# Kernel optimization log

Hardware: AMD Instinct MI355X
Metric: run time of the kernel (lower is better)

The kernel has to match this reference:

```python
"""One inference step of a 1-layer hybrid decoder trunk: parallel head groups (stick-breaking attention + gated linear attention) with adaLN conditioning, a squared-ReLU MLP and a final RMSNorm.

Inputs:
  x_prompt (BATCH, SEQ, D_MODEL), x_sample (DEC_BATCH, DEC_SEQ, D_MODEL)
  c_prompt (BATCH, D_MODEL), c_sample (DEC_BATCH, D_MODEL)  per-sequence conditioning
  cache_k, cache_v (DEPTH, N_PHYS, PAGE_SIZE, SB_HEADS, SB_HEAD_DIM)  paged stick-breaking K/V pool
  state_gla (DEPTH, DEC_BATCH, GLA_HEADS, GLA_KEY_DIM, GLA_VAL_DIM)  GLA recurrent state
  page_table (DEC_BATCH, N_PAGES) int32, N_PAGES = PAST_LEN // PAGE_SIZE
  weights (leading DEPTH axis per layer)
Returns the tuple:
  y_prompt (BATCH, SEQ, D_MODEL)
  y_sample (DEC_BATCH, DEC_SEQ, D_MODEL)
  k_prompt, v_prompt (DEPTH, BATCH, SEQ, SB_HEADS, SB_HEAD_DIM)   new K/V rows, positions 0..SEQ-1
  state_gla_prompt (DEPTH, BATCH, GLA_HEADS, GLA_KEY_DIM, GLA_VAL_DIM)   GLA state after SEQ tokens
  k_sample, v_sample (DEPTH, DEC_BATCH, DEC_SEQ, SB_HEADS, SB_HEAD_DIM)   new K/V rows, positions PAST_LEN..
  state_gla_sample (DEPTH, DEC_BATCH, GLA_HEADS, GLA_KEY_DIM, GLA_VAL_DIM)   GLA state after the new tokens
"""
import jax, jax.numpy as jnp
from jax import lax

D_MODEL = 1024
BATCH = 2
SEQ = 8192
DEPTH = 1
DEC_BATCH = 32
DEC_SEQ = 8
PAST_LEN = 8192
PAGE_SIZE = 128

SB_HEADS = 8
SB_HEAD_DIM = 64
SB_WIDTH = SB_HEADS * SB_HEAD_DIM
SB_BLOCK = 128
SB_BIAS_INIT = -6.0
GLA_HEADS = 4
GLA_KEY_DIM = 64
GLA_VAL_DIM = 128
GLA_QK_WIDTH = GLA_HEADS * GLA_KEY_DIM
GLA_V_WIDTH = GLA_HEADS * GLA_VAL_DIM
GLA_GATE_RANK = 16
GLA_GATE_TEMP = 16.0
GLA_CHUNK = 16
MIX_WIDTH = SB_WIDTH + GLA_V_WIDTH
D_FF = 4 * D_MODEL
NORM_EPS = 1e-6
IN_SPLITS = (SB_WIDTH, SB_WIDTH, SB_WIDTH, GLA_QK_WIDTH, GLA_QK_WIDTH, GLA_V_WIDTH, GLA_V_WIDTH, GLA_GATE_RANK)
IN_WIDTH = 3 * SB_WIDTH + 2 * GLA_QK_WIDTH + 2 * GLA_V_WIDTH + GLA_GATE_RANK


def rms_norm(x, gain):
    xf = x.astype(jnp.float32)
    y = xf * lax.rsqrt(jnp.mean(xf * xf, axis=-1, keepdims=True) + NORM_EPS)
    return (y * gain.astype(jnp.float32)).astype(x.dtype)


def split_columns(p):
    parts, start = [], 0
    for w in IN_SPLITS:
        parts.append(p[..., start:start + w])
        start += w
    return parts


def sb_block(q, k, v, q_pos, k_pos, bias):
    z = (jnp.einsum("bqhd,bkhd->bhqk", q, k).astype(jnp.float32) * (SB_HEAD_DIM ** -0.5)
         + bias.astype(jnp.float32)[None, :, None, None])
    causal = (k_pos[None, :] < q_pos[:, None])[None, None]
    log_stay = jnp.where(causal, jax.nn.log_sigmoid(-z), 0.0)
    log_after = lax.cumsum(log_stay, axis=3, reverse=True) - log_stay
    w = jnp.where(causal, jnp.exp(jax.nn.log_sigmoid(z) + log_after), 0.0)
    return jnp.einsum("bhqk,bkhd->bqhd", w.astype(v.dtype), v)


def stick_breaking_attention(q, k, v, q_offset, bias):
    B, Tq, H, Dh = q.shape
    Tk = k.shape[1]
    blk = SB_BLOCK if Tq % SB_BLOCK == 0 else Tq
    n = Tq // blk
    k_pos = jnp.arange(Tk, dtype=jnp.int32)
    q_pos = (q_offset + jnp.arange(Tq, dtype=jnp.int32)).reshape(n, blk)
    qb = q.reshape(B, n, blk, H, Dh).transpose(1, 0, 2, 3, 4)
    ob = lax.map(lambda a: sb_block(a[0], k, v, a[1], k_pos, bias), (qb, q_pos))
    return ob.transpose(1, 0, 2, 3, 4).reshape(B, Tq, H, Dh)


def gla_chunked(q, k, v, log_a, s0):
    B, T, H, DK = q.shape
    DV = v.shape[-1]
    C = GLA_CHUNK if T % GLA_CHUNK == 0 else T
    n = T // C

    def blocks(t):
        return t.astype(jnp.float32).reshape(B, n, C, H, t.shape[-1]).transpose(0, 3, 1, 2, 4)

    qc = blocks(q) * (DK ** -0.5)
    kc, vc, ac = blocks(k), blocks(v), blocks(log_a)
    b = jnp.cumsum(ac, axis=3)
    b_end = b[:, :, :, -1:, :]
    q_dec = qc * jnp.exp(b)
    k_inv = kc * jnp.exp(-b)
    tri = jnp.tril(jnp.ones((C, C), dtype=bool))
    scores = jnp.where(tri, jnp.einsum("bhncd,bhnsd->bhncs", q_dec, k_inv), 0.0)
    o_intra = jnp.einsum("bhncs,bhnsv->bhncv", scores, vc)
    ds = jnp.einsum("bhncd,bhncv->nbhdv", kc * jnp.exp(b_end - b), vc)
    decay = jnp.exp(b_end[:, :, :, 0, :]).transpose(2, 0, 1, 3)

    def step(s, inp):
        dec, d = inp
        return dec[..., None] * s + d, s

    s_final, s_start = lax.scan(step, s0.astype(jnp.float32), (decay, ds))
    o_inter = jnp.einsum("bhncd,nbhdv->bhncv", q_dec, s_start)
    o = (o_intra + o_inter).transpose(0, 2, 3, 1, 4).reshape(B, T, H, DV)
    return o.astype(v.dtype), s_final


def hybrid_layer(x, c, k_past, v_past, gla_s0, q_offset, w_ada, b_ada, g_mix, w_in, b_sb,
                 w_gla_gate, b_gla_gate, g_gla_out, w_out, g_ffn, w_up, w_down):
    B, T, _ = x.shape
    mod = jax.nn.silu(c) @ w_ada + b_ada
    sh1, sc1, ga1, sh2, sc2, ga2 = [m[:, None, :] for m in jnp.split(mod, 6, axis=-1)]
    h = rms_norm(x, g_mix) * (1.0 + sc1) + sh1
    q_sb, k_sb, v_sb, q_g, k_g, v_g, r_g, a_low = split_columns(h @ w_in)
    q_sb = q_sb.reshape(B, T, SB_HEADS, SB_HEAD_DIM)
    k_sb = k_sb.reshape(B, T, SB_HEADS, SB_HEAD_DIM)
    v_sb = v_sb.reshape(B, T, SB_HEADS, SB_HEAD_DIM)
    k_all = k_sb if k_past is None else jnp.concatenate([k_past, k_sb], axis=1)
    v_all = v_sb if v_past is None else jnp.concatenate([v_past, v_sb], axis=1)
    o_sb = stick_breaking_attention(q_sb, k_all, v_all, q_offset, b_sb).reshape(B, T, SB_WIDTH)
    log_a = jax.nn.log_sigmoid((a_low @ w_gla_gate + b_gla_gate).astype(jnp.float32)) / GLA_GATE_TEMP
    o_g, s_new = gla_chunked(q_g.reshape(B, T, GLA_HEADS, GLA_KEY_DIM),
                             k_g.reshape(B, T, GLA_HEADS, GLA_KEY_DIM),
                             v_g.reshape(B, T, GLA_HEADS, GLA_VAL_DIM),
                             log_a.reshape(B, T, GLA_HEADS, GLA_KEY_DIM), gla_s0)
    o_g = rms_norm(o_g, g_gla_out).reshape(B, T, GLA_V_WIDTH) * jax.nn.silu(r_g)
    x = x + ga1 * (jnp.concatenate([o_sb, o_g], axis=-1) @ w_out)
    h2 = rms_norm(x, g_ffn) * (1.0 + sc2) + sh2
    x = x + ga2 * (jnp.square(jax.nn.relu(h2 @ w_up)) @ w_down)
    return x, k_sb, v_sb, s_new


def setup_inputs(seed: int = 0) -> dict:
    key = jax.random.key(seed)
    ks = jax.random.split(key, 24)
    n_pages = PAST_LEN // PAGE_SIZE
    n_used = DEC_BATCH * n_pages
    n_phys = n_used + max(1, n_used // 4)
    f32 = jnp.float32
    nrm = lambda k, s, sc: jax.random.normal(k, s, f32) * sc
    perm = jax.random.permutation(ks[7], n_phys)[:n_used].astype(jnp.int32)
    return {
        "x_prompt": nrm(ks[0], (BATCH, SEQ, D_MODEL), 1.0),
        "x_sample": nrm(ks[1], (DEC_BATCH, DEC_SEQ, D_MODEL), 1.0),
        "c_prompt": nrm(ks[2], (BATCH, D_MODEL), 1.0),
        "c_sample": nrm(ks[3], (DEC_BATCH, D_MODEL), 1.0),
        "cache_k": nrm(ks[4], (DEPTH, n_phys, PAGE_SIZE, SB_HEADS, SB_HEAD_DIM), 1.0),
        "cache_v": nrm(ks[5], (DEPTH, n_phys, PAGE_SIZE, SB_HEADS, SB_HEAD_DIM), 1.0),
        "state_gla": nrm(ks[6], (DEPTH, DEC_BATCH, GLA_HEADS, GLA_KEY_DIM, GLA_VAL_DIM), 0.3),
        "page_table": perm.reshape(DEC_BATCH, n_pages),
        "w_ada": nrm(ks[8], (DEPTH, D_MODEL, 6 * D_MODEL), 0.5 * D_MODEL ** -0.5),
        "b_ada": nrm(ks[9], (DEPTH, 6 * D_MODEL), 0.01),
        "g_mix": 1.0 + nrm(ks[10], (DEPTH, D_MODEL), 0.02),
        "w_in": nrm(ks[11], (DEPTH, D_MODEL, IN_WIDTH), D_MODEL ** -0.5),
        "b_sb": SB_BIAS_INIT + nrm(ks[20], (DEPTH, SB_HEADS), 0.5),
        "w_gla_gate": nrm(ks[12], (DEPTH, GLA_GATE_RANK, GLA_QK_WIDTH), GLA_GATE_RANK ** -0.5),
        "b_gla_gate": nrm(ks[13], (DEPTH, GLA_QK_WIDTH), 0.01),
        "g_gla_out": 1.0 + nrm(ks[14], (DEPTH, GLA_VAL_DIM), 0.02),
        "w_out": nrm(ks[15], (DEPTH, MIX_WIDTH, D_MODEL), MIX_WIDTH ** -0.5),
        "g_ffn": 1.0 + nrm(ks[16], (DEPTH, D_MODEL), 0.02),
        "w_up": nrm(ks[17], (DEPTH, D_MODEL, D_FF), D_MODEL ** -0.5),
        "w_down": nrm(ks[18], (DEPTH, D_FF, D_MODEL), D_FF ** -0.5),
        "g_final": 1.0 + nrm(ks[19], (D_MODEL,), 0.02),
    }


def reference(x_prompt, x_sample, c_prompt, c_sample, cache_k, cache_v, state_gla, page_table,
              w_ada, b_ada, g_mix, w_in, b_sb, w_gla_gate, b_gla_gate, g_gla_out, w_out,
              g_ffn, w_up, w_down, g_final):
    n_dec = x_sample.shape[0]
    past_len = page_table.shape[1] * cache_k.shape[2]
    xp, xs = x_prompt, x_sample
    kp_l, vp_l, sp_l, ks_l, vs_l, ss_l = [], [], [], [], [], []
    for l in range(DEPTH):
        wl = (w_ada[l], b_ada[l], g_mix[l], w_in[l], b_sb[l], w_gla_gate[l], b_gla_gate[l],
              g_gla_out[l], w_out[l], g_ffn[l], w_up[l], w_down[l])
        s0 = jnp.zeros((xp.shape[0], GLA_HEADS, GLA_KEY_DIM, GLA_VAL_DIM), jnp.float32)
        xp, kp, vp, sp = hybrid_layer(xp, c_prompt, None, None, s0, 0, *wl)
        k_past = cache_k[l][page_table].reshape(n_dec, past_len, SB_HEADS, SB_HEAD_DIM)
        v_past = cache_v[l][page_table].reshape(n_dec, past_len, SB_HEADS, SB_HEAD_DIM)
        xs, kn, vn, sn = hybrid_layer(xs, c_sample, k_past, v_past, state_gla[l], past_len, *wl)
        kp_l.append(kp); vp_l.append(vp); sp_l.append(sp)
        ks_l.append(kn); vs_l.append(vn); ss_l.append(sn)
    y_prompt = rms_norm(xp, g_final)
    y_sample = rms_norm(xs, g_final)
    return (y_prompt, y_sample, jnp.stack(kp_l), jnp.stack(vp_l), jnp.stack(sp_l),
            jnp.stack(ks_l), jnp.stack(vs_l), jnp.stack(ss_l))
```

## Files before the change

### kernel.hip

```cpp
#include <hip/hip_runtime.h>
#include <hip/hip_bf16.h>
#include <cstdio>
#include <cstdint>
namespace pg8 {
#define PG8_LAS __attribute__((address_space(3)))
typedef unsigned short bf16_t;
typedef short bf16x8 __attribute__((ext_vector_type(8)));
typedef float f32x4 __attribute__((ext_vector_type(4)));
typedef unsigned u32x4 __attribute__((ext_vector_type(4)));
constexpr int BM = 256, BK = 64, HALF = 128, HTB = HALF * BK * 2  , STAGE_BYTES = 8 * HTB, NXCD = 8, WGM = 8;

__host__ __device__ __forceinline__ int lds_byte(int r, int c) { const int st = (r >> 4) * 2 + (c >> 5), rr = r & 15, cc = c & 31, ob = rr * 64 + cc * 2; return st * 1024 + (ob ^ (((ob >> 9) & 1) << 5)); }
__host__ __device__ __forceinline__ void stage_rc(int b, int& R, int& C) { const int st = b / 1024, sb = b % 1024, swz = sb ^ (((sb >> 9) & 1) << 5); R = (st >> 1) * 16 + swz / 64; C = (st & 1) * 32 + (swz % 64) / 2; }
__host__ __device__ __forceinline__ int perm32(int rho) { const int n = rho >> 4, i = rho & 15; return 8 * (i >> 2) + 4 * n + (i & 3); }

struct Unit { int pm, pn; };
struct Gemm { const bf16_t* A; const bf16_t* Bt; int M, N, K; };

struct StaticOrder {
    int nM, nN, nwg, G, c;
    __host__ __device__ void init(int M, int N, int G_, int c_) { nM = M / BM; nN = N / BM; nwg = nM * nN; G = G_; c = c_; }
    __host__ __device__ bool next(int i, Unit& u) const {
        const long L = (long)i * G + c; if (L >= nwg) return false;
        int wgid = (int)L; { const int q = nwg / NXCD, r = nwg % NXCD, xcd = wgid % NXCD, off = wgid / NXCD; wgid = (xcd < r ? xcd * (q + 1) : r * (q + 1) + (xcd - r) * q) + off; }
// ... 466 lines not shown
  { bf16*stg=(bf16*)(shm+LDS_OST)+wid*2048;
    #pragma unroll
    for(int r=0;r<16;++r){const int orow=sba::crow(r,hi);
      #pragma unroll
      for(int d0=0;d0<2;++d0)stg[orow*64+d0*32+r32]=__float2bfloat16(o[d0][r]);}
    asm volatile("s_waitcnt lgkmcnt(0)":::"memory");
    #pragma unroll
    for(int i=0;i<4;++i){const int row=i*8+(lane>>3),ch=lane&7; const u32x4 v=*(const u32x4*)(stg+row*64+ch*8); *(u32x4*)(Ow+(long)row*OP+ch*8)=v;} }
  asm volatile("s_waitcnt vmcnt(0) lgkmcnt(0)\n\ts_barrier":::"memory");
}
}
namespace sbd {
using sba::bf16x8; using sba::f32x16; using sba::u32x4; using sba::bf16; using sba::crow; using sba::cvtpk_s;
typedef float f32x4 __attribute__((ext_vector_type(4)));
#define RLXA __ATOMIC_RELAXED, __HIP_MEMORY_SCOPE_AGENT
template<bool NEWK> __device__ __forceinline__ void weights32(f32x16&c,float&carry,int hi,int q){
  #pragma unroll
  for(int r=0;r<16;++r){ float e=__builtin_amdgcn_exp2f(c[r]);
    if(NEWK){ const int kv=crow(r,hi); if(kv>=8||kv>=q)e=0.f; }
    c[r]=1.f+e; }
  float P2[4],P3[4],T[4],Tl[4],Th[4],off[4];
  #pragma unroll
  for(int k=0;k<4;++k){ P2[k]=c[4*k]*c[4*k+1]; P3[k]=P2[k]*c[4*k+2]; T[k]=__builtin_amdgcn_rcpf(P3[k]*c[4*k+3]); }
  #pragma unroll
  for(int k=0;k<4;++k){ auto s=__builtin_amdgcn_permlane32_swap(__float_as_uint(T[k]),__float_as_uint(T[k]),false,false); Tl[k]=__uint_as_float(s[0]); Th[k]=__uint_as_float(s[1]); }
  float E=carry;
  #pragma unroll
  for(int k=3;k>=0;--k){ off[k]=hi?E:E*Th[k]; E=E*(Tl[k]*Th[k]); }
  carry=E;
  #pragma unroll
  for(int k=0;k<4;++k){ const float g=T[k]*off[k], R1=c[4*k]*g, R2=P2[k]*g, R3=P3[k]*g; c[4*k]=R1-g; c[4*k+1]=R2-R1; c[4*k+2]=R3-R2; c[4*k+3]=off[k]-R3; }
}
struct Raw { f32x4 k[8]; f32x4 v[8]; };
typedef unsigned u32x2v __attribute__((ext_vector_type(2)));
__device__ __forceinline__ void load_tile(Raw&R,__amdgpu_buffer_rsrc_t rk,__amdgpu_buffer_rsrc_t rv,unsigned ub,int kvo){
  #pragma unroll
  for(int i=0;i<8;++i) R.k[i]=__builtin_bit_cast(f32x4,__builtin_amdgcn_raw_buffer_load_b128(rk,kvo,(int)(ub+(unsigned)i*8192u),2));
  #pragma unroll
  for(int i=0;i<8;++i) R.v[i]=__builtin_bit_cast(f32x4,__builtin_amdgcn_raw_buffer_load_b128(rv,kvo,(int)(ub+(unsigned)i*8192u),2));
}
struct Frag { bf16x8 k[4]; bf16x8 v[4]; };
__device__ __forceinline__ void cvt_tile(Frag&F,const Raw&R,__attribute__((address_space(3))) char*kl,int kwo,int kro,int vwo,int vro){
  #pragma unroll
  for(int i=0;i<8;++i){ u32x2v p; p[0]=cvtpk_s(R.k[i][0],R.k[i][1]); p[1]=cvtpk_s(R.k[i][2],R.k[i][3]); *(__attribute__((address_space(3))) u32x2v*)(kl+kwo+i*576)=p;
                        u32x2v q; q[0]=cvtpk_s(R.v[i][0],R.v[i][1]); q[1]=cvtpk_s(R.v[i][2],R.v[i][3]); *(__attribute__((address_space(3))) u32x2v*)(kl+4608+vwo+i*256)=q; }
  #pragma unroll
  for(int d0=0;d0<4;++d0) F.k[d0]=*(const __attribute__((address_space(3))) bf16x8*)(kl+kro+32*d0);
  #pragma unroll
  for(int d0=0;d0<2;++d0)
    #pragma unroll
    for(int ks=0;ks<2;++ks){ const sba::s16x4 lo=sba::vtr((sba::lds_cptr)(kl+4608+vro+d0*2048+ks*1024)), hh=sba::vtr((sba::lds_cptr)(kl+4608+vro+d0*2048+ks*1024+512));
      F.v[d0*2+ks]=(bf16x8){lo[0],lo[1],lo[2],lo[3],hh[0],hh[1],hh[2],hh[3]}; }
}
template<bool NEWK> __device__ __forceinline__ void tile_step(const Frag&F,const bf16x8*qr,const float bias2,f32x16*o,float&carry,int hi,int q){
  f32x16 c;
  #pragma unroll
  for(int r=0;r<16;++r)c[r]=bias2;
  #pragma unroll
  for(int d0=0;d0<4;++d0) c=SBA_MFMA(F.k[d0],qr[d0],c);
  weights32<NEWK>(c,carry,hi,q);
  u32x4 pw[2];
  #pragma unroll
  for(int k=0;k<2;++k)
    #pragma unroll
    for(int j=0;j<4;++j) pw[k][j]=cvtpk_s(c[8*k+2*j],c[8*k+2*j+1]);
  #pragma unroll
  for(int d0=0;d0<2;++d0)
    #pragma unroll
    for(int ks=0;ks<2;++ks) o[d0]=SBA_MFMA(__builtin_bit_cast(bf16x8,pw[ks]),F.v[d0*2+ks],o[d0]);
}
__device__ __forceinline__ void decode_wave(int smp,int j,int h,const float*cache_k,const float*cache_v,const int*page_table,const bf16*Q,const bf16*Kn,const bf16*Vn,const float*b_sb,
                                            float*part,float*rtot,unsigned*cnt,bf16*MIX,__attribute__((address_space(3))) char*kl){
  int tid_=threadIdx.x; asm volatile("":"+v"(tid_)); const int lane=tid_&63,r32=lane&31,hi=lane>>5;
  const float bias2=b_sb[h]*1.4426950408889634f;
  const long srow=16384+8*smp;
  bf16x8 qr[4];
  #pragma unroll
  for(int d0=0;d0<4;++d0){ bf16x8 z={0,0,0,0,0,0,0,0}; if(r32<8) z=*reinterpret_cast<const bf16x8*>(Q+(srow+r32)*512+h*64+d0*16+hi*8); qr[d0]=z; }
  f32x16 o[2]; o[0]=f32x16{}; o[1]=f32x16{}; float carry=1.f;
  if(j==7){
    Frag F;
    #pragma unroll
    for(int d0=0;d0<4;++d0){ bf16x8 z={0,0,0,0,0,0,0,0}; if(r32<8) z=*reinterpret_cast<const bf16x8*>(Kn+(srow+r32)*512+h*64+d0*16+hi*8); F.k[d0]=z; }
    #pragma unroll
    for(int d0=0;d0<2;++d0){
      bf16x8 z={0,0,0,0,0,0,0,0};
      #pragma unroll
      for(int jj=0;jj<4;++jj) z[jj]=*reinterpret_cast<const short*>(Vn+(srow+4*hi+jj)*512+h*64+32*d0+r32);
      F.v[d0*2]=z; F.v[d0*2+1]=(bf16x8){0,0,0,0,0,0,0,0}; }
    tile_step<true>(F,qr,bias2,o,carry,hi,r32);
  }
  const int*pt=page_table+smp*64+8*j;
  Raw R; Frag F;
  const int kvo=(lane>>4)*2048+(lane&15)*16;
  const int kwo=(lane>>4)*144+(lane&15)*8, kro=r32*144+16*hi;
  const int vwo=((lane&15)>>3)*2048+(lane>>4)*64+(lane&7)*8, vro=((lane>>4)&1)*32+(lane&3)*8+(4*hi+((lane&15)>>2))*64;
  const __amdgpu_buffer_rsrc_t rk=__builtin_amdgcn_make_buffer_rsrc((void*)cache_k,0,671088640,0x00020000), rv=__builtin_amdgcn_make_buffer_rsrc((void*)cache_v,0,671088640,0x00020000);
  #define UOFF(tt) ((unsigned)__builtin_amdgcn_readfirstlane((int)(((((unsigned)pt[(tt)>>2]*128u+(unsigned)(((tt)&3)*32))*8u+(unsigned)h)*64u)*4u)))
  #define LOADT(R_,tt) load_tile(R_,rk,rv,UOFF(tt),kvo)
  LOADT(R,31); cvt_tile(F,R,kl,kwo,kro,vwo,vro);
  for(int tt=31;tt>=0;--tt){
    if(tt>0) LOADT(R,tt-1);
    tile_step<false>(F,qr,bias2,o,carry,hi,r32);
    if(tt>0) cvt_tile(F,R,kl,kwo,kro,vwo,vro);
  }
  #undef UOFF
  #undef LOADT
  const int unit=smp*8+j;
  int l2_=threadIdx.x; asm volatile("":"+v"(l2_)); const int lane2=l2_&63, r32b=lane2&31, hib=lane2>>5;
  unsigned*pp=(unsigned*)part+((size_t)unit*8+h)*512;
  #pragma unroll
  for(int r=0;r<4;++r)
    #pragma unroll
    for(int d0=0;d0<2;++d0) __hip_atomic_store(pp+(r+4*hib)*64+32*d0+r32b,__float_as_uint(o[d0][r]),RLXA);
  if(lane2<8) __hip_atomic_store((unsigned*)rtot+((size_t)unit*8+h)*8+lane2,__float_as_uint(carry),RLXA);
  asm volatile("s_waitcnt vmcnt(0)":::"memory");
  unsigned old=0u;
  if(lane2==0) old=__hip_atomic_fetch_add(cnt+64*(smp*8+h),1u,RLXA);
  old=(unsigned)__builtin_amdgcn_readfirstlane((int)old);
  if(old==7u){
    const int q=lane2>>3,dc=(lane2&7)*8; float acc[8];
    #pragma unroll
    for(int i=0;i<8;++i)acc[i]=0.f;
    float f=1.f;
    for(int jj=7;jj>=0;--jj){ const size_t u=(size_t)smp*8+jj; const unsigned*src=(const unsigned*)part+(u*8+h)*512+q*64+dc;
      #pragma unroll
      for(int i=0;i<8;++i) acc[i]+=f*__uint_as_float(__hip_atomic_load(src+i,RLXA));
      f*=__uint_as_float(__hip_atomic_load((const unsigned*)rtot+(u*8+h)*8+q,RLXA)); }
    u32x4 w; w[0]=cvtpk_s(acc[0],acc[1]); w[1]=cvtpk_s(acc[2],acc[3]); w[2]=cvtpk_s(acc[4],acc[5]); w[3]=cvtpk_s(acc[6],acc[7]);
    *(u32x4*)(MIX+(srow+q)*1024+h*64+dc)=w;
  }
}
}
namespace gla {
using sba::bf16; using sba::cvtpk_s;
typedef short bf16x8 __attribute__((ext_vector_type(8)));
typedef short bf16x4 __attribute__((ext_vector_type(4)));
typedef float f32x4 __attribute__((ext_vector_type(4)));
typedef unsigned u32x4 __attribute__((ext_vector_type(4)));
typedef unsigned u32x2 __attribute__((ext_vector_type(2)));
#define GLAS __attribute__((address_space(3)))
constexpr int GP=1792;
constexpr int L_QD=0,L_KI=9216,L_KET=18432,L_VT=27648,L_DEC=46080,L_EXR=46336,L_TOT=46592,L_SSQ=48640,L_END=50688;
#define GMFMA(a,b,c) __builtin_amdgcn_mfma_f32_16x16x32_bf16((a),(b),(c),0,0,0)
__device__ __forceinline__ float bf2f(short s){ return __uint_as_float(((unsigned)(unsigned short)s)<<16); }
__device__ __forceinline__ short f2bf(float f){ return (short)(cvtpk_s(f,0.f)&0xffffu); }
template<int MODE,bool FULL> __device__ __forceinline__ void chunk(const bf16*G,bf16*MIX,long m0,int ntok,int h,GLAS char*L,f32x4(&S)[4],const float(&wg)[16],float bg,float gain,float&dseg){
  int tid_=threadIdx.x; asm volatile("":"+v"(tid_)); const int tid=tid_,lane=tid&63,c=lane,fr=lane&15,fq=lane>>4; const int w=__builtin_amdgcn_readfirstlane(tid>>6); const int g=w;
  const short*Gs=(const short*)G;
  float bl[8]; float run=0.f;
  bf16x8 al0[8],al1[8]; short kraw[8],qraw[8],vraw[16];
  #pragma unroll
  for(int i=0;i<8;++i){ const int t=8*g+i; const bool ok=FULL||t<ntok; const long row=ok?(m0+t):m0; const bf16x8*ap=(const bf16x8*)(Gs+row*GP+1536); al0[i]=ap[0]; al1[i]=ap[1];
    kraw[i]=Gs[row*GP+256+64*h+c]; qraw[i]=(MODE==1)?Gs[row*GP+64*h+c]:(short)0; }
  #pragma unroll
  for(int i=0;i<16;++i){ const int t=16*(tid>>7)+i; const bool ok=FULL||t<ntok; const long row=ok?(m0+t):m0; vraw[i]=Gs[row*GP+512+128*h+(tid&127)]; }
  #pragma unroll
// ... 91 lines not shown
  #pragma unroll
  for(int j=0;j<16;++j) wg[j]=w_gate[j*256+64*h+lane];
  bg=b_gate[64*h+lane]; gain=g_out[16*w+(lane&15)];
}
__device__ __forceinline__ void pass1_unit(int unit,const bf16*G,const float*w_gate,const float*b_gate,const float*g_out,float*SLOC,float*DSEG,GLAS char*L){
  const int bh=unit>>5,sseg=unit&31,b=bh>>2,h=bh&3; const int tid=threadIdx.x;
  float wg[16],bg,gain; load_consts(h,w_gate,b_gate,g_out,wg,bg,gain);
  f32x4 S[4];
  #pragma unroll
  for(int mt=0;mt<4;++mt)S[mt]=(f32x4){0.f,0.f,0.f,0.f};
  float dseg=1.f; const long m0=(long)b*8192+256*sseg;
  for(int ch=0;ch<4;++ch) chunk<0,true>(G,nullptr,m0+64*ch,64,h,L,S,wg,bg,gain,dseg);
  f32x4*dst=(f32x4*)(SLOC+((size_t)unit*512+tid)*16);
  #pragma unroll
  for(int mt=0;mt<4;++mt)dst[mt]=S[mt];
  if(tid<64)DSEG[unit*64+tid]=dseg;
}
__device__ __forceinline__ void pass3_unit(int unit,const bf16*G,bf16*MIX,const float*w_gate,const float*b_gate,const float*g_out,const float*SLOC,const float*DSEG,float*sfin_base,GLAS char*L){
  const int bh=unit>>5,sseg=unit&31,b=bh>>2,h=bh&3; const int tid=threadIdx.x,lane=tid&63,fr=lane&15,fq=lane>>4,w=tid>>6;
  float wg[16],bg,gain; load_consts(h,w_gate,b_gate,g_out,wg,bg,gain);
  f32x4 S[4];
  #pragma unroll
  for(int mt=0;mt<4;++mt)S[mt]=(f32x4){0.f,0.f,0.f,0.f};
  #pragma unroll 4
  for(int j=0;j<sseg;++j){ const int uj=bh*32+j; const f32x4*src=(const f32x4*)(SLOC+((size_t)uj*512+tid)*16);
    #pragma unroll
    for(int mt=0;mt<4;++mt){ const f32x4 d4=*(const f32x4*)(DSEG+uj*64+16*mt+4*fq); S[mt]=S[mt]*d4+src[mt]; } }
  float dseg=1.f; const long m0=(long)b*8192+256*sseg;
  for(int ch=0;ch<4;++ch) chunk<1,true>(G,MIX,m0+64*ch,64,h,L,S,wg,bg,gain,dseg);
  if(sseg==31){ float*o=sfin_base+(size_t)bh*8192;
    #pragma unroll
    for(int mt=0;mt<4;++mt)
      #pragma unroll
      for(int i=0;i<4;++i) o[(16*mt+4*fq+i)*128+16*w+fr]=S[mt][i]; }
}
__device__ __forceinline__ void sample_unit(int unit,const bf16*G,bf16*MIX,const float*w_gate,const float*b_gate,const float*g_out,const float*s0,float*sout,GLAS char*L){
  const int smp=unit>>2,h=unit&3; const int tid=threadIdx.x,lane=tid&63,fr=lane&15,fq=lane>>4,w=tid>>6;
  float wg[16],bg,gain; load_consts(h,w_gate,b_gate,g_out,wg,bg,gain);
  f32x4 S[4]; const float*si=s0+(size_t)unit*8192; float*so=sout+(size_t)unit*8192;
  #pragma unroll
  for(int mt=0;mt<4;++mt)
    #pragma unroll
    for(int i=0;i<4;++i) S[mt][i]=si[(16*mt+4*fq+i)*128+16*w+fr];
  float dseg=1.f;
  chunk<1,false>(G,MIX,16384+8*(long)smp,8,h,L,S,wg,bg,gain,dseg);
  #pragma unroll
  for(int mt=0;mt<4;++mt)
    #pragma unroll
    for(int i=0;i<4;++i) so[(16*mt+4*fq+i)*128+16*w+fr]=S[mt][i];
}
}
namespace thin {
using sba::bf16x8; using sba::f32x16; using sba::crow;
template<int KS,class Epi> __device__ __forceinline__ void run(const unsigned short*A,int lda,const unsigned short*Bt,int ldb,int K,int ntn,int tile0,int ntiles,__attribute__((address_space(3))) float*red,const Epi&epi){
  int tid_=threadIdx.x; asm volatile("":"+v"(tid_)); const int lane=tid_&63,r32=lane&31,hi=lane>>5; const int w=__builtin_amdgcn_readfirstlane(tid_>>6);
  const int sub=w/KS,kp=w%KS,tile=tile0+sub; const bool live=tile<ntiles; const int tm=live?tile/ntn:0,tn=live?tile%ntn:0;
  const int klen=K/KS,k0=kp*klen;
  const unsigned short*ap=A+(size_t)(32*tm+r32)*lda+k0+8*hi; const unsigned short*bp=Bt+(size_t)(32*tn+r32)*ldb+k0+8*hi;
  f32x16 acc=f32x16{};
  if(live){
    #pragma unroll 8
    for(int k=0;k<klen;k+=16){ const bf16x8 a=*(const bf16x8*)(ap+k), b=*(const bf16x8*)(bp+k); acc=__builtin_amdgcn_mfma_f32_32x32x16_bf16(a,b,acc,0,0,0); } }
  #pragma unroll
  for(int r=0;r<16;++r) red[(w*16+r)*64+lane]=acc[r];
  __syncthreads();
  if(kp==0&&live){
    #pragma unroll
    for(int r=0;r<16;++r){ float v=0.f;
      #pragma unroll
      for(int p=0;p<KS;++p) v+=red[((sub*KS+p)*16+r)*64+lane];
      epi(32*tm+crow(r,hi),32*tn+r32,v); } }
  __syncthreads();
}
struct EpiResGateS { const float*base; float*out; const float*gate; int ld;
  __device__ __forceinline__ void operator()(int row,int col,float v)const{ const size_t o=(size_t)row*ld+col; out[o]=base[o]+gate[(size_t)(2+(row>>3))*6144+col]*v; } };
struct EpiRelu2S { unsigned short*H; int ld;
  __device__ __forceinline__ void operator()(int row,int col,float v)const{ const float a=fmaxf(v,0.f); H[(size_t)row*ld+col]=(unsigned short)(sba::cvtpk_s(a*a,0.f)&0xffffu); } };
}
__device__ __forceinline__ float wave_sum(float v) {
#pragma unroll
    for (int o = 1; o < 64; o <<= 1) v += __shfl_xor(v, o);
    return v;
}
__device__ __forceinline__ void p0_transpose_item(const float* W, int K, int Nreal, int Npad, bf16* WT, LAS float* scr, int item, int lane) {
    const int nblk = Npad / 32, kb = item / nblk, nb = item % nblk, k0 = 64 * kb, n0 = 32 * nb;
    const int n = n0 + (lane & 31);
#pragma unroll 8
    for (int i = 0; i < 32; ++i) { const int kk = 2 * i + (lane >> 5); scr[kk * 33 + (lane & 31)] = (n < Nreal) ? W[(size_t)(k0 + kk) * Nreal + n] : 0.f; }
    LDS_WAIT(); asm volatile("" ::: "memory");
    const int c = lane & 7;
#pragma unroll
    for (int j = 0; j < 4; ++j) { const int nn = (lane >> 3) + 8 * j; const LAS float* s = scr + (8 * c) * 33 + nn;
        v4u o; o.x = pk2(s[0 * 33], s[1 * 33]); o.y = pk2(s[2 * 33], s[3 * 33]); o.z = pk2(s[4 * 33], s[5 * 33]); o.w = pk2(s[6 * 33], s[7 * 33]);
        *(GAS v4u*)(WT + (size_t)(n0 + nn) * K + k0 + 8 * c) = o; }
    LDS_WAIT(); asm volatile("" ::: "memory");
}
__device__ __forceinline__ void norm_mod_row_bf16(int lane, const float* xrow, const float* gain, const float* sc, const float* sh, bf16* orow) {
    const f32x4* xr = (const f32x4*)xrow + lane; f32x4 v[4]; float s = 0.f;
#pragma unroll
    for (int j = 0; j < 4; ++j) { v[j] = xr[64 * j]; s += (v[j].x * v[j].x + v[j].y * v[j].y) + (v[j].z * v[j].z + v[j].w * v[j].w); }
    const float rstd = rsqrtf(wave_sum(s) * (1.f / D) + NORM_EPS);
    unsigned long long* o8 = (unsigned long long*)orow + lane;
#pragma unroll
    for (int j = 0; j < 4; ++j) { const f32x4 g = ((const f32x4*)gain)[lane + 64 * j], a = ((const f32x4*)sc)[lane + 64 * j], b = ((const f32x4*)sh)[lane + 64 * j];
        const f32x4 y = v[j] * rstd * g * (a + 1.f) + b;
        o8[64 * j] = (unsigned long long)pk2(y.x, y.y) | ((unsigned long long)pk2(y.z, y.w) << 32); }
}
__device__ __forceinline__ void norm_row_f32_inplace(int lane, float* xrow, const float* gain) {
    f32x4* xr = (f32x4*)xrow + lane; f32x4 v[4]; float s = 0.f;
#pragma unroll
    for (int j = 0; j < 4; ++j) { v[j] = xr[64 * j]; s += (v[j].x * v[j].x + v[j].y * v[j].y) + (v[j].z * v[j].z + v[j].w * v[j].w); }
    const float rstd = rsqrtf(wave_sum(s) * (1.f / D) + NORM_EPS);
#pragma unroll
    for (int j = 0; j < 4; ++j) { const f32x4 g = ((const f32x4*)gain)[lane + 64 * j]; xr[64 * j] = v[j] * rstd * g; }
}
__device__ __forceinline__ int bidx_of_row(int m) { return m < MP ? (m >> 13) : 2 + ((m - MP) >> 3); }

struct Args { const float* in[21]; const int* page_table; float* out; unsigned char* ws; };
static_assert(sizeof(Args) == 24 * 8, "Args has no padding");

__global__ void __launch_bounds__(NWAVES * 64, 2) mk_fwd(Args args) {
    extern __shared__ __attribute__((aligned(16))) unsigned char lds[];
    LAS unsigned char* L = (LAS unsigned char*)lds;
    volatile LAS unsigned* MISC = (volatile LAS unsigned*)(L + MISC_OFF);
    const int tid = threadIdx.x, lane = tid & 63, wave = __builtin_amdgcn_readfirstlane(tid >> 6);
    const int G = gridDim.x; const int bx = blockIdx.x; const int vcu = (G % 8 == 0) ? (bx % 8) * (G / 8) + bx / 8 : bx;
    unsigned char* ws = args.ws;
    unsigned* ctl = (unsigned*)(ws + WS_CTL);
    const float *x_prompt = args.in[0], *x_sample = args.in[1], *c_prompt = args.in[2], *c_sample = args.in[3], *cache_k = args.in[4], *cache_v = args.in[5], *state_gla = args.in[6];
    const float *w_ada = args.in[8], *b_ada = args.in[9], *g_mix = args.in[10], *w_in = args.in[11], *b_sb = args.in[12], *w_gate = args.in[13], *b_gate = args.in[14], *g_gla_out = args.in[15];
// ... 22 lines not shown
        const __amdgpu_buffer_rsrc_t rw = __builtin_amdgcn_make_buffer_rsrc((void*)w_ada, 0, D * MODW * 4, 0x00020000);
        float acc[NMODR];
#pragma unroll
        for (int r = 0; r < NMODR; ++r) acc[r] = 0.f;
#pragma unroll 1
        for (int kb = 0; kb < 128; kb += 16) {
            float wv[16];
#pragma unroll
            for (int i = 0; i < 16; ++i) wv[i] = __uint_as_float(__builtin_amdgcn_raw_buffer_load_b32(rw, col * 4, (k0 + kb + i) * MODW * 4, 2));
#pragma unroll
            for (int i = 0; i < 16; ++i) { const int k = k0 + kb + i;
#pragma unroll
                for (int r = 0; r < NMODR; ++r) acc[r] += s[k * NMODR + r] * wv[i];
                if ((i & 1) == 1) { asm volatile("" ::: "memory"); __builtin_amdgcn_sched_barrier(0); } }
        }
        __syncthreads();
        LAS float* red = (LAS float*)L;
#pragma unroll
        for (int r = 0; r < NMODR; ++r) red[(wave * NMODR + r) * 64 + lane] = acc[r];
        __syncthreads();
        for (int o = tid; o < NMODR * 64; o += NWAVES * 64) { const int r = o >> 6, l = o & 63; float t = b_ada[64 * vcu + l];
#pragma unroll
            for (int w8 = 0; w8 < 8; ++w8) t += red[(w8 * NMODR + r) * 64 + l];
            MOD[r * MODW + 64 * vcu + l] = t; }
        __syncthreads();
    }
    {
        LAS float* scr = (LAS float*)(L + wave * 16384);
        constexpr int I_IN = (D / 64) * (NIN / 32), I_O = (D / 64) * (D / 32), I_UP = (D / 64) * (FF / 32), I_DN = (FF / 64) * (D / 32);
        constexpr int NITEMS = I_IN + I_O + I_UP + I_DN;
        const bool split = G > 96; const int tw = split ? (vcu - 96) * NWAVES + wave : gw, TNW = split ? (G - 96) * NWAVES : NGW;
        if (!split || vcu >= 96)
        for (int it = tw; it < NITEMS; it += TNW) {
            int r = it;
            if (r < I_IN) { p0_transpose_item(w_in, D, NIN_REAL, NIN, Win_t, scr, r, lane); continue; } r -= I_IN;
            if (r < I_O) { p0_transpose_item(w_out, D, D, D, Wo_t, scr, r, lane); continue; } r -= I_O;
            if (r < I_UP) { p0_transpose_item(w_up, D, FF, FF, Wup_t, scr, r, lane); continue; } r -= I_UP;
            p0_transpose_item(w_down, FF, D, D, Wdn_t, scr, r, lane);
        }
    }
    __syncthreads();
    }
    xcd_barrier(bar);
#ifdef PROBE_P0B
    for (int rep_ = 0; rep_ < 2; ++rep_)
#endif
    for (int m = gw; m < M; m += NGW) { const float* xr = m < MP ? x_prompt + (size_t)m * D : x_sample + (size_t)(m - MP) * D; const float* md = MOD + (size_t)bidx_of_row(m) * MODW;
        norm_mod_row_bf16(lane, xr, g_mix, md + 1024, md, XN + (size_t)m * D); }
    xcd_barrier(bar);
#ifdef PROBE_P1
    for (int rep_ = 0; rep_ < 2; ++rep_)
#endif
    {
        pg8::Gemm g{XN, Win_t, M, NIN, D}; pg8::StaticOrder S; S.init(M, NIN, G, bx);
        pg8::EpiInProj E{QB, KB, VB, GB, out + OK_P, out + OV_P, out + OK_S - (size_t)MP * 512, out + OV_S - (size_t)MP * 512, QSCALE};
        pg8::gemm_phase<pg8::EpiInProj, pg8::StaticOrder, true, true>(L, g, S, E);
    }
    xcd_barrier(bar);
#if defined(PROBE_GLA2) || defined(PROBE_GLA1)
    for (int rep_ = 0; rep_ < 2; ++rep_)
#endif
    for (int u = vcu; u < 256; u += G) gla::pass1_unit(u, (const gla::bf16*)GB, w_gate, b_gate, g_gla_out, SLOC, DSEG, (LAS char*)L);
    xcd_barrier(bar);
    for (int rep = 0; rep < 2; ++rep) {
        const bool do_sb = ((vcu & 1) == rep);
        if (do_sb) {
#ifdef PROBE_SB2
            for (int rep_ = 0; rep_ < 2; ++rep_)
#endif
            for (int v = vcu; v < 256; v += G) {
                const int bh = v >> 4, s = v & 15, b = bh >> 3, h = bh & 7; const float bias2 = b_sb[h] * 1.4426950408889634f;
                sb8::attn_unit(b, h, 31 - s, (const sba::bf16*)QB, (const sba::bf16*)KB, (const sba::bf16*)VB, (sba::bf16*)MIX, (char*)lds, bias2);
                sb8::attn_unit(b, h, s, (const sba::bf16*)QB, (const sba::bf16*)KB, (const sba::bf16*)VB, (sba::bf16*)MIX, (char*)lds, bias2);
            }
        } else {
#ifdef PROBE_DEC2
            for (int rep_ = 0; rep_ < 2; ++rep_)
#endif
            for (int u = vcu; u < 256; u += G)
                sbd::decode_wave(u >> 3, u & 7, wave, cache_k, cache_v, args.page_table, (const sba::bf16*)QB, (const sba::bf16*)KB, (const sba::bf16*)VB, b_sb, DPART, DRTOT, ctl + CW_DEC, (sba::bf16*)MIX, (LAS char*)L + wave * 9216);
            asm volatile("s_waitcnt vmcnt(0)" ::: "memory"); __syncthreads();
        }
    }
#if defined(PROBE_GLA2)
    for (int rep_ = 0; rep_ < 2; ++rep_)
#endif
    for (int u = vcu; u < 256; u += G) gla::pass3_unit(u, (const gla::bf16*)GB, (gla::bf16*)MIX, w_gate, b_gate, g_gla_out, SLOC, DSEG, out + OSG_P, (LAS char*)L);
    for (int u = vcu; u < 128; u += G) gla::sample_unit(u, (const gla::bf16*)GB, (gla::bf16*)MIX, w_gate, b_gate, g_gla_out, state_gla, out + OSG_S, (LAS char*)L);
    xcd_barrier(bar);
#ifdef PROBE_P3
    for (int rep_ = 0; rep_ < 2; ++rep_)
#endif
    {
        pg8::Gemm g{MIX, Wo_t, MP, D, D}; pg8::StaticOrder S; S.init(MP, D, G, bx);
        pg8::EpiResGate E{x_prompt, x_sample - (size_t)MP * D, X1, MOD + 2048};
        pg8::gemm_phase<pg8::EpiResGate, pg8::StaticOrder, true, true>(L, g, S, E);
        thin::EpiResGateS Es{x_sample, X1 + (size_t)MP * D, MOD + 2048, D};
        for (int t0 = vcu; t0 < 256; t0 += G) thin::run<8>(MIX + (size_t)MP * D, D, Wo_t, D, D, 32, t0, 256, (LAS float*)L, Es);
    }
    xcd_barrier(bar);
#ifdef PROBE_BAR10
    for (int rep_ = 0; rep_ < 10; ++rep_) xcd_barrier(bar);
#endif
#ifdef PROBE_P3B
    for (int rep_ = 0; rep_ < 2; ++rep_)
#endif
    for (int m = gw; m < M; m += NGW) { const float* md = MOD + (size_t)bidx_of_row(m) * MODW; norm_mod_row_bf16(lane, X1 + (size_t)m * D, g_ffn, md + 4096, md + 3072, XN + (size_t)m * D); }
    xcd_barrier(bar);
#ifdef PROBE_P4
    for (int rep_ = 0; rep_ < 2; ++rep_)
#endif
    {
        pg8::Gemm g{XN, Wup_t, MP, FF, D}; pg8::StaticOrder S; S.init(MP, FF, G, bx);
        pg8::EpiRelu2 E{HB, FF};
        pg8::gemm_phase<pg8::EpiRelu2, pg8::StaticOrder, true, true>(L, g, S, E);
        thin::EpiRelu2S Es{HB + (size_t)MP * FF, FF};
        for (int t0 = 4 * vcu; t0 < 1024; t0 += 4 * G) thin::run<2>(XN + (size_t)MP * D, D, Wup_t, D, D, 128, t0, 1024, (LAS float*)L, Es);
    }
    xcd_barrier(bar);
#ifdef PROBE_P5
    for (int rep_ = 0; rep_ < 2; ++rep_)
#endif
    {
        pg8::Gemm g{HB, Wdn_t, MP, D, FF}; pg8::StaticOrder S; S.init(MP, D, G, bx);
        pg8::EpiResGate E{X1, X1, out + OY, MOD + 5120};
        pg8::gemm_phase<pg8::EpiResGate, pg8::StaticOrder, true, true>(L, g, S, E);
        thin::EpiResGateS Es{X1 + (size_t)MP * D, out + OY + (size_t)MP * D, MOD + 5120, D};
        for (int t0 = vcu; t0 < 256; t0 += G) thin::run<8>(HB + (size_t)MP * FF, FF, Wdn_t, FF, FF, 32, t0, 256, (LAS float*)L, Es);
    }
    xcd_barrier(bar);
    for (int m = gw; m < M; m += NGW) norm_row_f32_inplace(lane, out + OY + (size_t)m * D, g_final);
}

extern "C" void kernel_launch(void* const* d_in, const int* in_sizes, int n_in, void* d_out, int out_size, void* d_ws, size_t ws_size, hipStream_t stream) {
    static int grid = 0;
    if (grid == 0) {
        if (n_in != 21 || (size_t)out_size != OUT_TOTAL || ws_size < WS_END) { fprintf(stderr, "kernel_launch: unexpected sizes: n_in %d out %d ws %zu\n", n_in, out_size, ws_size); grid = -1; return; }
        int dev = 0, cus = 0, per_cu = 0;
        if (hipGetDevice(&dev) != hipSuccess || hipDeviceGetAttribute(&cus, hipDeviceAttributeMultiprocessorCount, dev) != hipSuccess) { grid = -1; return; }
        if (hipFuncSetAttribute((const void*)mk_fwd, hipFuncAttributeMaxDynamicSharedMemorySize, LDS_BYTES) != hipSuccess) { fprintf(stderr, "kernel_launch: hipFuncSetAttribute failed\n"); grid = -1; return; }
        if (hipOccupancyMaxActiveBlocksPerMultiprocessor(&per_cu, (const void*)mk_fwd, NWAVES * 64, LDS_BYTES) != hipSuccess || per_cu < 1) { fprintf(stderr, "kernel_launch: occupancy query says %d\n", per_cu); }
        (void)hipGetLastError();
        grid = cus;
    }
    if (grid < 0) return;
    if (hipMemsetAsync((char*)d_ws + WS_CTL, 0, CTL_ZERO_BYTES, stream) != hipSuccess) return;
    Args a{};
    for (int i = 0; i < 21; ++i) a.in[i] = (const float*)d_in[i];
    a.page_table = (const int*)d_in[7]; a.out = (float*)d_out; a.ws = (unsigned char*)d_ws;
    hipLaunchKernelGGL(mk_fwd, dim3(grid), dim3(NWAVES * 64), LDS_BYTES, stream, a);
    const hipError_t le = hipPeekAtLastError();
    if (le != hipSuccess) fprintf(stderr, "kernel_launch: launch failed: %s\n", hipGetErrorName(le));
}
```

Before: 1.044 ms.

## Stage thin GEMM operands in LDS, split in-proj tail, double-buffer decode loads

The thin GEMM helper now loads 32x64 A/B tiles with coalesced row loads, stages them through per-wave LDS and prefetches the next K step, replacing strided per-lane global fragment loads. The prompt in-projection runs the big tiled GEMM only over the first 3072 columns. The 16-column gate-rank tail and the whole decode-token in-projection move to the thin path, with new epilogues. The stick-breaking decode loop now keeps two raw K/V tiles in flight, and Q fragments live in LDS rather than registers to ease register pressure. The cost is a larger per-wave LDS slice and more LDS traffic.

Result: no change. 1.034 ms (-1.0%).

```diff
diff --git a/kernel.hip b/kernel.hip
--- a/kernel.hip
+++ b/kernel.hip
@@ -542,12 +542,13 @@
     for(int ks=0;ks<2;++ks){ const sba::s16x4 lo=sba::vtr((sba::lds_cptr)(kl+4608+vro+d0*2048+ks*1024)), hh=sba::vtr((sba::lds_cptr)(kl+4608+vro+d0*2048+ks*1024+512));
       F.v[d0*2+ks]=(bf16x8){lo[0],lo[1],lo[2],lo[3],hh[0],hh[1],hh[2],hh[3]}; }
 }
-template<bool NEWK> __device__ __forceinline__ void tile_step(const Frag&F,const bf16x8*qr,const float bias2,f32x16*o,float&carry,int hi,int q){
+template<bool NEWK> __device__ __forceinline__ void tile_step(const Frag&F,const __attribute__((address_space(3))) char*ql,const float bias2,f32x16*o,float&carry,int hi,int q){
   f32x16 c;
   #pragma unroll
   for(int r=0;r<16;++r)c[r]=bias2;
-  #pragma unroll
-  for(int d0=0;d0<4;++d0) c=SBA_MFMA(F.k[d0],qr[d0],c);
+  unsigned qo=(unsigned)(uintptr_t)ql; asm volatile("":"+v"(qo));
+  #pragma unroll
+  for(int d0=0;d0<4;++d0){ const bf16x8 qf=*(const __attribute__((address_space(3))) bf16x8*)(uintptr_t)(qo+d0*1024); c=SBA_MFMA(F.k[d0],qf,c); }
   weights32<NEWK>(c,carry,hi,q);
   u32x4 pw[2];
   #pragma unroll
@@ -564,9 +565,9 @@
   int tid_=threadIdx.x; asm volatile("":"+v"(tid_)); const int lane=tid_&63,r32=lane&31,hi=lane>>5;
   const float bias2=b_sb[h]*1.4426950408889634f;
   const long srow=16384+8*smp;
-  bf16x8 qr[4];
-  #pragma unroll
-  for(int d0=0;d0<4;++d0){ bf16x8 z={0,0,0,0,0,0,0,0}; if(r32<8) z=*reinterpret_cast<const bf16x8*>(Q+(srow+r32)*512+h*64+d0*16+hi*8); qr[d0]=z; }
+  const __attribute__((address_space(3))) char*ql=kl+8704+lane*16;
+  #pragma unroll
+  for(int d0=0;d0<4;++d0){ bf16x8 z={0,0,0,0,0,0,0,0}; if(r32<8) z=*reinterpret_cast<const bf16x8*>(Q+(srow+r32)*512+h*64+d0*16+hi*8); *(__attribute__((address_space(3))) bf16x8*)(kl+8704+lane*16+d0*1024)=z; }
   f32x16 o[2]; o[0]=f32x16{}; o[1]=f32x16{}; float carry=1.f;
   if(j==7){
     Frag F;
@@ -578,7 +579,7 @@
       #pragma unroll
       for(int jj=0;jj<4;++jj) z[jj]=*reinterpret_cast<const short*>(Vn+(srow+4*hi+jj)*512+h*64+32*d0+r32);
       F.v[d0*2]=z; F.v[d0*2+1]=(bf16x8){0,0,0,0,0,0,0,0}; }
-    tile_step<true>(F,qr,bias2,o,carry,hi,r32);
+    tile_step<true>(F,ql,bias2,o,carry,hi,r32);
   }
   const int*pt=page_table+smp*64+8*j;
   Raw R; Frag F;
@@ -588,11 +589,13 @@
   const __amdgpu_buffer_rsrc_t rk=__builtin_amdgcn_make_buffer_rsrc((void*)cache_k,0,671088640,0x00020000), rv=__builtin_amdgcn_make_buffer_rsrc((void*)cache_v,0,671088640,0x00020000);
   #define UOFF(tt) ((unsigned)__builtin_amdgcn_readfirstlane((int)(((((unsigned)pt[(tt)>>2]*128u+(unsigned)(((tt)&3)*32))*8u+(unsigned)h)*64u)*4u)))
   #define LOADT(R_,tt) load_tile(R_,rk,rv,UOFF(tt),kvo)
-  LOADT(R,31); cvt_tile(F,R,kl,kwo,kro,vwo,vro);
-  for(int tt=31;tt>=0;--tt){
-    if(tt>0) LOADT(R,tt-1);
-    tile_step<false>(F,qr,bias2,o,carry,hi,r32);
-    if(tt>0) cvt_tile(F,R,kl,kwo,kro,vwo,vro);
+  Raw R1;
+  LOADT(R,31); LOADT(R1,30);
+  for(int tt=31;tt>0;tt-=2){
+    cvt_tile(F,R,kl,kwo,kro,vwo,vro); if(tt>=2) LOADT(R,tt-2);
+    tile_step<false>(F,ql,bias2,o,carry,hi,r32);
+    cvt_tile(F,R1,kl,kwo,kro,vwo,vro); if(tt>=3) LOADT(R1,tt-3);
+    tile_step<false>(F,ql,bias2,o,carry,hi,r32);
   }
   #undef UOFF
   #undef LOADT
@@ -790,15 +793,31 @@
 }
 namespace thin {
 using sba::bf16x8; using sba::f32x16; using sba::crow;
-template<int KS,class Epi> __device__ __forceinline__ void run(const unsigned short*A,int lda,const unsigned short*Bt,int ldb,int K,int ntn,int tile0,int ntiles,__attribute__((address_space(3))) float*red,const Epi&epi){
+template<int KS,class Epi> __device__ __forceinline__ void run(const unsigned short*A,int lda,const unsigned short*Bt,int ldb,int K,int ntn,int tile0,int ntiles,__attribute__((address_space(3))) char*lds,const Epi&epi){
+  typedef unsigned u32x4t __attribute__((ext_vector_type(4)));
   int tid_=threadIdx.x; asm volatile("":"+v"(tid_)); const int lane=tid_&63,r32=lane&31,hi=lane>>5; const int w=__builtin_amdgcn_readfirstlane(tid_>>6);
   const int sub=w/KS,kp=w%KS,tile=tile0+sub; const bool live=tile<ntiles; const int tm=live?tile/ntn:0,tn=live?tile%ntn:0;
   const int klen=K/KS,k0=kp*klen;
-  const unsigned short*ap=A+(size_t)(32*tm+r32)*lda+k0+8*hi; const unsigned short*bp=Bt+(size_t)(32*tn+r32)*ldb+k0+8*hi;
+  __attribute__((address_space(3))) char*sa=lds+w*9216; __attribute__((address_space(3))) char*sb=sa+4608;
+  __attribute__((address_space(3))) float*red=(__attribute__((address_space(3))) float*)(lds+73728);
+  const int lrow=lane>>3,lch=lane&7;
+  const unsigned short*ap=A+(size_t)(32*tm+lrow)*lda+k0+8*lch; const unsigned short*bp=Bt+(size_t)(32*tn+lrow)*ldb+k0+8*lch;
+  const int wo=lrow*144+lch*16, ro=r32*144+16*hi;
   f32x16 acc=f32x16{};
   if(live){
-    #pragma unroll 8
-    for(int k=0;k<klen;k+=16){ const bf16x8 a=*(const bf16x8*)(ap+k), b=*(const bf16x8*)(bp+k); acc=__builtin_amdgcn_mfma_f32_32x32x16_bf16(a,b,acc,0,0,0); } }
+    u32x4t ra[4],rb[4];
+    #pragma unroll
+    for(int i=0;i<4;++i){ ra[i]=*(const u32x4t*)(ap+(size_t)8*i*lda); rb[i]=*(const u32x4t*)(bp+(size_t)8*i*ldb); }
+    for(int k=0;k<klen;k+=64){
+      #pragma unroll
+      for(int i=0;i<4;++i){ *(__attribute__((address_space(3))) u32x4t*)(sa+wo+i*1152)=ra[i]; *(__attribute__((address_space(3))) u32x4t*)(sb+wo+i*1152)=rb[i]; }
+      if(k+64<klen){
+        #pragma unroll
+        for(int i=0;i<4;++i){ ra[i]=*(const u32x4t*)(ap+(size_t)8*i*lda+k+64); rb[i]=*(const u32x4t*)(bp+(size_t)8*i*ldb+k+64); } }
+      #pragma unroll
+      for(int kk=0;kk<4;++kk){ const bf16x8 a=*(const __attribute__((address_space(3))) bf16x8*)(sa+ro+32*kk), b=*(const __attribute__((address_space(3))) bf16x8*)(sb+ro+32*kk);
+        acc=__builtin_amdgcn_mfma_f32_32x32x16_bf16(a,b,acc,0,0,0); }
+    } }
   #pragma unroll
   for(int r=0;r<16;++r) red[(w*16+r)*64+lane]=acc[r];
   __syncthreads();
@@ -814,6 +833,14 @@
   __device__ __forceinline__ void operator()(int row,int col,float v)const{ const size_t o=(size_t)row*ld+col; out[o]=base[o]+gate[(size_t)(2+(row>>3))*6144+col]*v; } };
 struct EpiRelu2S { unsigned short*H; int ld;
   __device__ __forceinline__ void operator()(int row,int col,float v)const{ const float a=fmaxf(v,0.f); H[(size_t)row*ld+col]=(unsigned short)(sba::cvtpk_s(a*a,0.f)&0xffffu); } };
+struct EpiALow { unsigned short*G;
+  __device__ __forceinline__ void operator()(int row,int col,float v)const{ if(col<16) G[(size_t)row*1792+1536+col]=(unsigned short)(sba::cvtpk_s(v,0.f)&0xffffu); } };
+struct EpiInProjS { unsigned short*Q,*K,*V,*G; float*kS,*vS; float qscale;
+  __device__ __forceinline__ void operator()(int row,int col,float v)const{
+    if(col<512) Q[(size_t)row*512+col]=(unsigned short)(sba::cvtpk_s(v*qscale,0.f)&0xffffu);
+    else if(col<1024){ K[(size_t)row*512+col-512]=(unsigned short)(sba::cvtpk_s(v,0.f)&0xffffu); kS[(size_t)row*512+col-512]=v; }
+    else if(col<1536){ V[(size_t)row*512+col-1024]=(unsigned short)(sba::cvtpk_s(v,0.f)&0xffffu); vS[(size_t)row*512+col-1024]=v; }
+    else G[(size_t)row*1792+col-1536]=(unsigned short)(sba::cvtpk_s(v,0.f)&0xffffu); } };
 }
 __device__ __forceinline__ float wave_sum(float v) {
 #pragma unroll
@@ -942,9 +969,13 @@
     for (int rep_ = 0; rep_ < 2; ++rep_)
 #endif
     {
-        pg8::Gemm g{XN, Win_t, M, NIN, D}; pg8::StaticOrder S; S.init(M, NIN, G, bx);
+        pg8::Gemm g{XN, Win_t, MP, 3072, D}; pg8::StaticOrder S; S.init(MP, 3072, G, bx);
         pg8::EpiInProj E{QB, KB, VB, GB, out + OK_P, out + OV_P, out + OK_S - (size_t)MP * 512, out + OV_S - (size_t)MP * 512, QSCALE};
         pg8::gemm_phase<pg8::EpiInProj, pg8::StaticOrder, true, true>(L, g, S, E);
+        thin::EpiALow Ea{GB};
+        for (int t0 = 4 * vcu; t0 < 512; t0 += 4 * G) thin::run<2>(XN, D, Win_t + (size_t)3072 * D, D, D, 1, t0, 512, (LAS char*)L, Ea);
+        thin::EpiInProjS Es{QB + (size_t)MP * 512, KB + (size_t)MP * 512, VB + (size_t)MP * 512, GB + (size_t)MP * 1792, out + OK_S, out + OV_S, QSCALE};
+        for (int t0 = 4 * vcu; t0 < 776; t0 += 4 * G) thin::run<2>(XN + (size_t)MP * D, D, Win_t, D, D, 97, t0, 776, (LAS char*)L, Es);
     }
     xcd_barrier(bar);
 #if defined(PROBE_GLA2) || defined(PROBE_GLA1)
@@ -968,7 +999,7 @@
             for (int rep_ = 0; rep_ < 2; ++rep_)
 #endif
             for (int u = vcu; u < 256; u += G)
-                sbd::decode_wave(u >> 3, u & 7, wave, cache_k, cache_v, args.page_table, (const sba::bf16*)QB, (const sba::bf16*)KB, (const sba::bf16*)VB, b_sb, DPART, DRTOT, ctl + CW_DEC, (sba::bf16*)MIX, (LAS char*)L + wave * 9216);
+                sbd::decode_wave(u >> 3, u & 7, wave, cache_k, cache_v, args.page_table, (const sba::bf16*)QB, (const sba::bf16*)KB, (const sba::bf16*)VB, b_sb, DPART, DRTOT, ctl + CW_DEC, (sba::bf16*)MIX, (LAS char*)L + wave * 12800);
             asm volatile("s_waitcnt vmcnt(0)" ::: "memory"); __syncthreads();
         }
     }
@@ -986,7 +1017,7 @@
         pg8::EpiResGate E{x_prompt, x_sample - (size_t)MP * D, X1, MOD + 2048};
         pg8::gemm_phase<pg8::EpiResGate, pg8::StaticOrder, true, true>(L, g, S, E);
         thin::EpiResGateS Es{x_sample, X1 + (size_t)MP * D, MOD + 2048, D};
-        for (int t0 = vcu; t0 < 256; t0 += G) thin::run<8>(MIX + (size_t)MP * D, D, Wo_t, D, D, 32, t0, 256, (LAS float*)L, Es);
+        for (int t0 = vcu; t0 < 256; t0 += G) thin::run<8>(MIX + (size_t)MP * D, D, Wo_t, D, D, 32, t0, 256, (LAS char*)L, Es);
     }
     xcd_barrier(bar);
 #ifdef PROBE_BAR10
@@ -1005,7 +1036,7 @@
         pg8::EpiRelu2 E{HB, FF};
         pg8::gemm_phase<pg8::EpiRelu2, pg8::StaticOrder, true, true>(L, g, S, E);
         thin::EpiRelu2S Es{HB + (size_t)MP * FF, FF};
-        for (int t0 = 4 * vcu; t0 < 1024; t0 += 4 * G) thin::run<2>(XN + (size_t)MP * D, D, Wup_t, D, D, 128, t0, 1024, (LAS float*)L, Es);
+        for (int t0 = 4 * vcu; t0 < 1024; t0 += 4 * G) thin::run<2>(XN + (size_t)MP * D, D, Wup_t, D, D, 128, t0, 1024, (LAS char*)L, Es);
     }
     xcd_barrier(bar);
 #ifdef PROBE_P5
@@ -1016,7 +1047,7 @@
         pg8::EpiResGate E{X1, X1, out + OY, MOD + 5120};
         pg8::gemm_phase<pg8::EpiResGate, pg8::StaticOrder, true, true>(L, g, S, E);
         thin::EpiResGateS Es{X1 + (size_t)MP * D, out + OY + (size_t)MP * D, MOD + 5120, D};
-        for (int t0 = vcu; t0 < 256; t0 += G) thin::run<8>(HB + (size_t)MP * FF, FF, Wdn_t, FF, FF, 32, t0, 256, (LAS float*)L, Es);
+        for (int t0 = vcu; t0 < 256; t0 += G) thin::run<8>(HB + (size_t)MP * FF, FF, Wdn_t, FF, FF, 32, t0, 256, (LAS char*)L, Es);
     }
     xcd_barrier(bar);
     for (int m = gw; m < M; m += NGW) norm_row_f32_inplace(lane, out + OY + (size_t)m * D, g_final);
```
